# Performance work log

Hardware: AMD Instinct MI355X
Metric: run time of the kernel (lower is better)

Reference implementation:

```python
import math
import jax
import jax.numpy as jnp
from jax import lax

D_MODEL = 1024
BATCH = 4
SEQ = 4096
DEPTH = 4
DEC_BATCH = 8
DEC_SEQ = 64
PAST_LEN = 1024

N_ATT_HEADS = 8
HEAD_DIM = 64
D_ATT = N_ATT_HEADS * HEAD_DIM
D_SSM = D_MODEL - D_ATT
D_MIX = D_ATT + D_SSM
SSM_GROUP = 16
N_SSM_GROUPS = D_SSM // SSM_GROUP
SSM_STATE = 64
D_FF = ((8 * D_MODEL + 3 * 256 - 1) // (3 * 256)) * 256
D_IN = 3 * D_ATT + N_ATT_HEADS + D_SSM
Q_BLOCK = 128
FORGET_BIAS_INIT = 2.0
EPS = 1e-6


def _rmsnorm(x, g):
    x32 = x.astype(jnp.float32)
    y = x32 * lax.rsqrt(jnp.mean(x32 * x32, axis=-1, keepdims=True) + EPS) * g.astype(jnp.float32)
    return y.astype(x.dtype)


def _heads(t):
    b, n, _ = t.shape
    return t.reshape(b, n, N_ATT_HEADS, HEAD_DIM).transpose(0, 2, 1, 3)


def _fox_attention(q, k, v, f_q, f_k, q_pos, k_pos):
    s = jnp.einsum("bhqd,bhkd->bhqk", q, k).astype(jnp.float32) * (HEAD_DIM ** -0.5)
    s = s + f_q[..., :, None] - f_k[..., None, :]
    s = jnp.where(k_pos[None, :] <= q_pos[:, None], s, -jnp.inf)
    p = jax.nn.softmax(s, axis=-1)
    return jnp.einsum("bhqk,bhkd->bhqd", p.astype(v.dtype), v)


def _fox_prompt(q, k, v, logf):
    b, h, s, d = q.shape
    nb = s // Q_BLOCK
    f_cum = jnp.cumsum(logf, axis=-1)
    pos = jnp.arange(s)
    qb = q.reshape(b, h, nb, Q_BLOCK, d).transpose(2, 0, 1, 3, 4)
    fb = f_cum.reshape(b, h, nb, Q_BLOCK).transpose(2, 0, 1, 3)
    pb = pos.reshape(nb, Q_BLOCK)
    out = lax.map(lambda a: _fox_attention(a[0], k, v, a[1], f_cum, a[2], pos), (qb, fb, pb))
    return out.transpose(1, 2, 0, 3, 4).reshape(b, h, s, d)


def _ssm_combine(left, right):
    a_l, b_l = left
    a_r, b_r = right
    return (a_l * a_r, a_r * b_l + b_r)


def _s5_mix(u, p, h0):
    bsz, t, _ = u.shape
    f32 = jnp.float32
    u32 = u.astype(f32).reshape(bsz, t, N_SSM_GROUPS, SSM_GROUP)
    lam = lax.complex(p["ssm_a_re"].astype(f32), p["ssm_a_im"].astype(f32))
    dt = jnp.exp(p["ssm_log_dt"].astype(f32))[:, None]
    a_bar = jnp.exp(lam * dt)
    b_c = lax.complex(p["ssm_b_re"].astype(f32), p["ssm_b_im"].astype(f32))
    b_bar = ((a_bar - 1.0) / lam)[..., None] * b_c
    bu = jnp.einsum("btgm,gpm->btgp", u32.astype(jnp.complex64), b_bar)
    if h0 is not None:
        bu = bu.at[:, 0].add(a_bar[None] * h0)
    a_seq = jnp.broadcast_to(a_bar, bu.shape)
    _, h = lax.associative_scan(_ssm_combine, (a_seq, bu), axis=1)
    c_c = lax.complex(p["ssm_c_re"].astype(f32), p["ssm_c_im"].astype(f32))
    y = jnp.einsum("btgp,gmp->btgm", h, c_c).real
    y = y + p["ssm_d"].astype(f32).reshape(N_SSM_GROUPS, SSM_GROUP) * u32
    z = jax.nn.gelu(y.reshape(bsz, t, D_SSM))
    out = z * jax.nn.sigmoid(z @ p["w_glu"].astype(f32))
    return out.astype(u.dtype), h[:, -1]


def _layer(x, c, p, past):
    bsz, t, _ = x.shape
    mod = jax.nn.silu(c) @ p["w_ada"] + p["b_ada"]
    sh1, sc1, g1, sh2, sc2, g2 = jnp.split(mod[:, None, :], 6, axis=-1)
    hm = _rmsnorm(x, p["g_pre_mix"]) * (1.0 + sc1) + sh1
    proj = hm @ p["w_in"]
    q = _heads(proj[..., :D_ATT])
    k = _heads(proj[..., D_ATT:2 * D_ATT])
    v = _heads(proj[..., 2 * D_ATT:3 * D_ATT])
    gate_logit = proj[..., 3 * D_ATT:3 * D_ATT + N_ATT_HEADS].astype(jnp.float32)
    logf = jax.nn.log_sigmoid(gate_logit + p["b_forget"].astype(jnp.float32)).transpose(0, 2, 1)
    u = proj[..., 3 * D_ATT + N_ATT_HEADS:]
    if past is None:
        att = _fox_prompt(q, k, v, logf)
        h0 = None
    else:
        k_past, v_past, logf_past, h0_re, h0_im = past
        n_past = k_past.shape[2]
        k_all = jnp.concatenate([k_past.astype(k.dtype), k], axis=2)
        v_all = jnp.concatenate([v_past.astype(v.dtype), v], axis=2)
        f_cum = jnp.cumsum(jnp.concatenate([logf_past.astype(jnp.float32), logf], axis=-1), axis=-1)
        att = _fox_attention(q, k_all, v_all, f_cum[..., n_past:], f_cum,
                             n_past + jnp.arange(t), jnp.arange(n_past + t))
        h0 = lax.complex(h0_re.astype(jnp.float32), h0_im.astype(jnp.float32))
    ssm_out, h_last = _s5_mix(u, p, h0)
    mix = jnp.concatenate([att.transpose(0, 2, 1, 3).reshape(bsz, t, D_ATT), ssm_out], axis=-1)
    x = x + g1 * _rmsnorm(mix @ p["w_out"], p["g_post_mix"])
    hf = _rmsnorm(x, p["g_pre_ffn"]) * (1.0 + sc2) + sh2
    f = (jax.nn.silu(hf @ p["w_gate"]) * (hf @ p["w_up"])) @ p["w_down"]
    x = x + g2 * _rmsnorm(f, p["g_post_ffn"])
    return x, (k, v, logf, h_last.real, h_last.imag)


def setup_inputs(seed: int = 0) -> dict:
    key = jax.random.key(seed)
    ks = jax.random.split(key, 32)
    f32 = jnp.float32

    def nrm(k, shape, scale):
        return jax.random.normal(k, shape, f32) * scale

    n_idx = jnp.arange(SSM_STATE, dtype=f32)
    G, P, M = N_SSM_GROUPS, SSM_STATE, SSM_GROUP
    return {
        "x_prompt": nrm(ks[0], (BATCH, SEQ, D_MODEL), 1.0),
        "x_sample": nrm(ks[1], (DEC_BATCH, DEC_SEQ, D_MODEL), 1.0),
        "c_prompt": nrm(ks[2], (BATCH, D_MODEL), 1.0),
        "c_sample": nrm(ks[3], (DEC_BATCH, D_MODEL), 1.0),
        "cache_k": nrm(ks[4], (DEPTH, DEC_BATCH, N_ATT_HEADS, PAST_LEN, HEAD_DIM), 1.0),
        "cache_v": nrm(ks[5], (DEPTH, DEC_BATCH, N_ATT_HEADS, PAST_LEN, HEAD_DIM), 1.0),
        "cache_logf": jax.nn.log_sigmoid(FORGET_BIAS_INIT + nrm(ks[6], (DEPTH, DEC_BATCH, N_ATT_HEADS, PAST_LEN), 0.5)),
        "state_ssm_re": nrm(ks[7], (DEPTH, DEC_BATCH, G, P), 0.5),
        "state_ssm_im": nrm(ks[8], (DEPTH, DEC_BATCH, G, P), 0.5),
        "w_ada": nrm(ks[9], (DEPTH, D_MODEL, 6 * D_MODEL), D_MODEL ** -0.5),
        "b_ada": nrm(ks[10], (DEPTH, 6 * D_MODEL), 0.02),
        "g_pre_mix": 1.0 + nrm(ks[11], (DEPTH, D_MODEL), 0.02),
        "g_post_mix": 1.0 + nrm(ks[12], (DEPTH, D_MODEL), 0.02),
        "g_pre_ffn": 1.0 + nrm(ks[13], (DEPTH, D_MODEL), 0.02),
        "g_post_ffn": 1.0 + nrm(ks[14], (DEPTH, D_MODEL), 0.02),
        "w_in": nrm(ks[15], (DEPTH, D_MODEL, D_IN), D_MODEL ** -0.5),
        "b_forget": FORGET_BIAS_INIT + nrm(ks[16], (DEPTH, N_ATT_HEADS), 0.1),
        "ssm_a_re": -0.5 + nrm(ks[17], (DEPTH, G, P), 0.01),
        "ssm_a_im": math.pi * n_idx + nrm(ks[18], (DEPTH, G, P), 0.01),
        "ssm_log_dt": jax.random.uniform(ks[19], (DEPTH, G), f32, math.log(1e-3), math.log(1e-1)),
        "ssm_b_re": nrm(ks[20], (DEPTH, G, P, M), (2 * M) ** -0.5),
        "ssm_b_im": nrm(ks[21], (DEPTH, G, P, M), (2 * M) ** -0.5),
        "ssm_c_re": nrm(ks[22], (DEPTH, G, M, P), P ** -0.5),
        "ssm_c_im": nrm(ks[23], (DEPTH, G, M, P), P ** -0.5),
        "ssm_d": nrm(ks[24], (DEPTH, D_SSM), 1.0),
        "w_glu": nrm(ks[25], (DEPTH, D_SSM, D_SSM), D_SSM ** -0.5),
        "w_out": nrm(ks[26], (DEPTH, D_MIX, D_MODEL), D_MIX ** -0.5),
        "w_gate": nrm(ks[27], (DEPTH, D_MODEL, D_FF), D_MODEL ** -0.5),
        "w_up": nrm(ks[28], (DEPTH, D_MODEL, D_FF), D_MODEL ** -0.5),
        "w_down": nrm(ks[29], (DEPTH, D_FF, D_MODEL), D_FF ** -0.5),
    }


def reference(x_prompt, x_sample, c_prompt, c_sample, cache_k, cache_v, cache_logf,
              state_ssm_re, state_ssm_im, w_ada, b_ada, g_pre_mix, g_post_mix, g_pre_ffn,
              g_post_ffn, w_in, b_forget, ssm_a_re, ssm_a_im, ssm_log_dt, ssm_b_re, ssm_b_im,
              ssm_c_re, ssm_c_im, ssm_d, w_glu, w_out, w_gate, w_up, w_down):
    yp, ys = x_prompt, x_sample
    kp, vp, lp, rp, ip = [], [], [], [], []
    ks_, vs_, ls_, rs_, is_ = [], [], [], [], []
    for l in range(DEPTH):
        p = {
            "w_ada": w_ada[l], "b_ada": b_ada[l],
            "g_pre_mix": g_pre_mix[l], "g_post_mix": g_post_mix[l],
            "g_pre_ffn": g_pre_ffn[l], "g_post_ffn": g_post_ffn[l],
            "w_in": w_in[l], "b_forget": b_forget[l],
            "ssm_a_re": ssm_a_re[l], "ssm_a_im": ssm_a_im[l], "ssm_log_dt": ssm_log_dt[l],
            "ssm_b_re": ssm_b_re[l], "ssm_b_im": ssm_b_im[l],
            "ssm_c_re": ssm_c_re[l], "ssm_c_im": ssm_c_im[l], "ssm_d": ssm_d[l],
            "w_glu": w_glu[l], "w_out": w_out[l],
            "w_gate": w_gate[l], "w_up": w_up[l], "w_down": w_down[l],
        }
        yp, (k1, v1, l1, r1, i1) = _layer(yp, c_prompt, p, None)
        ys, (k2, v2, l2, r2, i2) = _layer(ys, c_sample, p, (cache_k[l], cache_v[l], cache_logf[l],
                                                            state_ssm_re[l], state_ssm_im[l]))
        kp.append(k1); vp.append(v1); lp.append(l1); rp.append(r1); ip.append(i1)
        ks_.append(k2); vs_.append(v2); ls_.append(l2); rs_.append(r2); is_.append(i2)
    return (yp, ys,
            jnp.stack(kp), jnp.stack(vp), jnp.stack(lp), jnp.stack(rp), jnp.stack(ip),
            jnp.stack(ks_), jnp.stack(vs_), jnp.stack(ls_), jnp.stack(rs_), jnp.stack(is_))
```

## Files before the change

### kernel.hip

```cpp
#include <hip/hip_runtime.h>
#include <hip/hip_cooperative_groups.h>
#include <cstdio>
#include <cstdint>
namespace cg = cooperative_groups;

#define LAS __attribute__((address_space(3)))
typedef unsigned short bf16_t;
typedef short bf16x8 __attribute__((ext_vector_type(8)));
typedef float f32x4 __attribute__((ext_vector_type(4)));
typedef float f32x16 __attribute__((ext_vector_type(16)));
typedef float f32x8 __attribute__((ext_vector_type(8)));
typedef unsigned u32x4 __attribute__((ext_vector_type(4)));
typedef unsigned u32x2 __attribute__((ext_vector_type(2)));

constexpr int DM = 1024, NPR = 16384, NSM = 512, MT = 16896, NL = 4, NH = 8, HD = 64;
constexpr int SEQ = 4096, PAST = 1024, DSEQ = 64, KVS = 1088, DFF = 2816, DIN = 2056;
constexpr int NG = 32, NP = 64, MG = 16, LC = 16, NCH = MT / LC  , CHP = 1280  , UAK = 384;
constexpr float C2 = 0.125f * 1.4426950408889634f, LOG2E = 1.4426950408889634f, EPS = 1e-6f;
constexpr size_t O_YP = 0, O_KP = 17301504, O_VP = 50855936, O_LP = 84410368, O_RP = 84934656, O_IP = 84967424,
                 O_KS = 85000192, O_VS = 86048768, O_LS = 87097344, O_RS = 87113728, O_IS = 87179264, O_END = 87244800;
constexpr size_t MiB = 1u << 20;
constexpr size_t WS_CTL = 1536 * 1024, CTL_BYTES = 16384;
constexpr int LDS_MISC = 131072 + 64;
constexpr size_t WS_MOD = 0, WS_WG = 2 * MiB, WS_A16 = 2 * MiB + 256 * 1024, WS_BIASP = 3 * MiB, WS_BIASS = 3 * MiB + 512 * 1024, WS_KMAX = 2 * MiB + 384 * 1024;
constexpr size_t WS_WIN = 4 * MiB, WS_WV = 16 * MiB, WS_WGLU = 20 * MiB, WS_WOUT = 22 * MiB, WS_WGU = 30 * MiB, WS_WD = 74 * MiB;
constexpr size_t WS_BT3 = 96 * MiB, WS_BT1 = 120 * MiB, WS_HM = 130 * MiB, WS_X = 164 * MiB, WS_F1 = 230 * MiB, WS_MIX = 264 * MiB;
constexpr size_t WS_Q = 298 * MiB, WS_KP = 315 * MiB, WS_VTP = 331 * MiB, WS_KS = 347 * MiB, WS_VTS = 356 * MiB, WS_UA = 365 * MiB,
                 WS_E = 395 * MiB, WS_Z = 415 * MiB, WS_H = 298 * MiB, WS_FS1 = 435 * MiB, WS_FS2 = 443 * MiB, WS_END = 465 * MiB;
constexpr int LDS_BYTES = 151552;
#ifndef PH_MASK
#define PH_MASK 0xffffffffu
#endif
#define PH(k) if (PH_MASK & (1u << (k)))

__device__ __forceinline__ unsigned cvt_pk_bf16(float lo, float hi) { unsigned r; asm volatile("v_cvt_pk_bf16_f32 %0, %1, %2" : "=v"(r) : "v"(lo), "v"(hi)); return r; }
__device__ __forceinline__ bf16_t f2bf(float f) { return (bf16_t)(cvt_pk_bf16(f, 0.f) & 0xffffu); }
__device__ __forceinline__ float bf2f(unsigned short b) { return __uint_as_float(((unsigned)b) << 16); }
__device__ __forceinline__ int opq(int x) { asm volatile("" : "+v"(x)); return x; }
__device__ __forceinline__ float bperm(float v, int srclane) { return __int_as_float(__builtin_amdgcn_ds_bpermute(srclane << 2, __float_as_int(v))); }
__device__ __forceinline__ float dpp_f(float v, const int ctrl) { return v; }
#define DPPADD(v, ctrl) v += __int_as_float(__builtin_amdgcn_update_dpp(0, __float_as_int(v), ctrl, 0xF, 0xF, true))
__device__ __forceinline__ float wave_sum(float v, int ln) {
    (void)ln;
    DPPADD(v, 0xB1);
    DPPADD(v, 0x4E);
    DPPADD(v, 0x141);
    DPPADD(v, 0x140);
    const float r0 = __int_as_float(__builtin_amdgcn_readlane(__float_as_int(v), 0)), r1 = __int_as_float(__builtin_amdgcn_readlane(__float_as_int(v), 16));
    const float r2 = __int_as_float(__builtin_amdgcn_readlane(__float_as_int(v), 32)), r3 = __int_as_float(__builtin_amdgcn_readlane(__float_as_int(v), 48));
    return (r0 + r1) + (r2 + r3);
}
__device__ __forceinline__ float sigm(float x) { return __builtin_amdgcn_rcpf(1.f + __builtin_amdgcn_exp2f(-1.4426950408889634f * x)); }
__device__ __forceinline__ float silu_f(float x) { return x * sigm(x); }
__device__ __forceinline__ float gelu_f(float x) { const float u = 0.7978845608028654f * (x + 0.044715f * x * x * x); return x * sigm(2.f * u); }
__device__ __forceinline__ float logsig(float x) { return fminf(x, 0.f) - log1pf(__expf(-fabsf(x))); }

namespace pg8 {
constexpr int BM = 256, BK = 64, HALF = 128, HTB = HALF * BK * 2, STAGE_BYTES = 8 * HTB, NXCD = 8, WGM = 8;
__host__ __device__ __forceinline__ int lds_byte(int r, int c) { const int st = (r >> 4) * 2 + (c >> 5), rr = r & 15, cc = c & 31, ob = rr * 64 + cc * 2; return st * 1024 + (ob ^ (((ob >> 9) & 1) << 5)); }
__host__ __device__ __forceinline__ void stage_rc(int b, int& R, int& C) { const int st = b / 1024, sb = b % 1024, swz = sb ^ (((sb >> 9) & 1) << 5); R = (st >> 1) * 16 + swz / 64; C = (st & 1) * 32 + (swz % 64) / 2; }
__host__ __device__ __forceinline__ int perm32(int rho) { const int n = rho >> 4, i = rho & 15; return 8 * (i >> 2) + 4 * n + (i & 3); }
struct Unit { int pm, pn, ks, kind, nt; };
struct Gemm { const bf16_t* A; const bf16_t* Bt; int M, N, K, lda, ldb, gdiv; size_t gstrideB; unsigned kcb; const bf16_t* A1; const bf16_t* Bt1; };
struct StaticOrder {
    int nM, nN, nwg, G, c;
    __device__ __forceinline__ void init(int M, int N, int G_, int c_) { nM = M / BM; nN = N / BM; nwg = nM * nN; G = G_; c = c_; }
    __device__ __forceinline__ bool next(int i, Unit& u) const {
        const long L = (long)i * G + c; if (L >= nwg) return false;
        int wgid = (int)L; { const int q = nwg / NXCD, r = nwg % NXCD, xcd = wgid % NXCD, off = wgid / NXCD; wgid = (xcd < r ? xcd * (q + 1) : r * (q + 1) + (xcd - r) * q) + off; }
        const int nig = WGM * nN, gid = wgid / nig, fm = gid * WGM, gsz = (nM - fm) < WGM ? (nM - fm) : WGM;
        u.pm = fm + ((wgid % nig) % gsz); u.pn = (wgid % nig) / gsz; u.ks = 0; u.kind = 0; u.nt = 0; return true;
    }
};
struct SplitOrder {
    int nsub, G, c, S;
    __device__ __forceinline__ void init(int S_, int G_, int c_) { S = S_; nsub = 8 * S_; G = G_; c = c_; }
    __device__ __forceinline__ bool next(int i, Unit& u) const { const int idx = i * G + c; if (idx >= nsub) return false; u.ks = idx % S; const int t = idx / S; u.pn = t & 3; u.pm = 64 + (t >> 2); u.kind = 0; u.nt = 0; return true; }
};
struct VtOrder {
    int idx;
    __device__ __forceinline__ void init(int G_, int c_) { idx = c_ - (G_ - 116); }
    __device__ __forceinline__ bool next(int i, Unit& u) const { if (i != 0 || idx < 0 || idx >= 116) return false; u.pm = idx / 58; u.pn = idx - u.pm * 58; u.ks = 0; u.kind = 0; u.nt = 0; return true; }
};
struct VtSplitOrder {
    int c;
    __device__ __forceinline__ void init(int c_) { c = c_; }
    __device__ __forceinline__ bool next(int i, Unit& u) const { if (i != 0 || c >= 64) return false; const int tile = c >> 2; u.ks = c & 3; u.pm = tile >> 3; u.pn = 58 + (tile & 7); u.kind = 0; u.nt = 0; return true; }
};
struct PhaseAOrder {
    StaticOrder so; int c;
    __device__ __forceinline__ void init(int G_, int c_) { so.init(MT, 1536, G_, c_); c = c_; }
    __device__ __forceinline__ bool next(int i, Unit& u) const {
        Unit t = {0, 0, 0, 0, 0}; bool ok = false;
        if (i <= 1) ok = so.next(i, t);
        int pm = t.pm, pn = t.pn, ks = 0, kind = 0, nt = 0;
        if (i == 1 && !ok) { const int idx = c - 140; ok = idx >= 0 && idx < 116; pm = idx / 58; pn = idx - pm * 58; kind = 1; nt = 16; }
        if (i == 2) { ok = c < 64; const int tile = c >> 2; ks = c & 3; pm = tile >> 3; pn = 58 + (tile & 7); kind = 1; nt = 4; }
        u.pm = pm; u.pn = pn; u.ks = ks; u.kind = kind; u.nt = nt;
        return ok;
    }
};
struct MainSplitOrder {
    StaticOrder so; int c, S, nts;
    __device__ __forceinline__ void init(int G_, int c_, int S_, int nts_) { so.init(NPR, 1024, G_, c_); c = c_; S = S_; nts = nts_; }
    __device__ __forceinline__ bool next(int i, Unit& u) const {
        Unit t = {0, 0, 0, 0, 0}; bool ok = false;
        if (i == 0) ok = so.next(0, t);
        int pm = t.pm, pn = t.pn, ks = 0, nt = 0;
        if (i == 1) { ok = c < 8 * S; ks = c % S; const int tt = c / S; pn = tt & 3; pm = 64 + (tt >> 2); nt = nts; }
        u.pm = pm; u.pn = pn; u.ks = ks; u.kind = 0; u.nt = nt;
        return ok;
    }
};
template <class Epi, class Sched>
__device__ __forceinline__ void gemm_phase(LAS unsigned char* lds, const Gemm g, const Sched& S, const Epi& E, const int wave_id) {
    const int lane = (int)__builtin_amdgcn_mbcnt_hi(~0u, __builtin_amdgcn_mbcnt_lo(~0u, (unsigned)opq(0))), wid = wave_id, tid = wid * 64 + lane, wr = wid >> 2, wc = wid & 3, fr = lane & 15, fq = lane >> 4;
    unsigned voffA[2], voffB[2];
#pragma unroll
    for (int i = 0; i < 2; ++i) { int R, C; stage_rc(tid * 16 + i * 8192, R, C); const int Rb = (R & ~31) + perm32(R & 31);
        voffA[i] = (unsigned)(R * g.lda + C) * 2u; voffB[i] = (unsigned)(Rb * g.ldb + C) * 2u; }
    const unsigned kstep = (unsigned)(BK * 2);
    const unsigned hstepA = (unsigned)HALF * g.lda * 2, hstepB = (unsigned)HALF * g.ldb * 2, tstepA = 2 * hstepA, tstepB = 2 * hstepB;
    const unsigned ldsw = (unsigned)wid * 1024u;
    const int aoff = lds_byte(wr * 64 + fr, fq * 8), boff = lds_byte(wc * 32 + fr, fq * 8);
#define PG8_SA(b, h) (((b) * 2 + (h)) * HTB)
#define PG8_SB(b, h) ((4 + (b) * 2 + (h)) * HTB)
#define PG8_STAGE(bufoff, gbase, voff) do { _Pragma("unroll") for (int _i = 0; _i < 2; ++_i) \
        __builtin_amdgcn_global_load_lds((const unsigned*)((const char*)(gbase) + (voff)[_i]), (LAS unsigned*)(lds + (bufoff) + ldsw + _i * 8192), 16, 0, 0); } while (0)
#define PG8_LDA(dst, b, h) do { _Pragma("unroll") for (int m = 0; m < 4; ++m) _Pragma("unroll") for (int k = 0; k < 2; ++k) dst[m][k] = *(const LAS bf16x8*)(lds + PG8_SA(b, h) + aoff + m * 2048 + k * 1024); } while (0)
#define PG8_LDB(dst, b, h) do { _Pragma("unroll") for (int n = 0; n < 2; ++n) _Pragma("unroll") for (int k = 0; k < 2; ++k) dst[n][k] = *(const LAS bf16x8*)(lds + PG8_SB(b, h) + boff + n * 2048 + k * 1024); } while (0)
#define PG8_MMA(ai, bj, At, Bt) do { __builtin_amdgcn_s_setprio(1); _Pragma("unroll") for (int m = 0; m < 4; ++m) _Pragma("unroll") for (int n = 0; n < 2; ++n) _Pragma("unroll") for (int k = 0; k < 2; ++k) \
        acc[ai][bj][m][n] = __builtin_amdgcn_mfma_f32_16x16x32_bf16(Bt[n][k], At[m][k], acc[ai][bj][m][n], 0, 0, 0); __builtin_amdgcn_s_setprio(0); } while (0)
#define PG8_WAIT_V(n) asm volatile("s_waitcnt vmcnt(" #n ")" ::: "memory")
#define PG8_WAIT_L(n) asm volatile("s_waitcnt lgkmcnt(" #n ")" ::: "memory")
#define PG8_BAR __builtin_amdgcn_s_barrier()
#define PG8_SCHED __builtin_amdgcn_sched_barrier(0)
    Unit cur = {0, 0, 0, 0, 0}, nxt = {0, 0, 0, 0, 0}; int ui = 0;
    if (!S.next(0, cur)) return;
    f32x4 acc[2][2][4][2];
    const float zf = __int_as_float(opq(0)); const f32x4 zero4 = (f32x4){zf, zf, zf, zf};
#pragma unroll
    for (int a = 0; a < 2; ++a)
#pragma unroll
        for (int b = 0; b < 2; ++b)
#pragma unroll
            for (int m = 0; m < 4; ++m)
#pragma unroll
                for (int n = 0; n < 2; ++n) acc[a][b][m][n] = zero4;
    bf16x8 At[4][2], B0[2][2], B1[2][2];
    const char* cA = (const char*)(cur.kind ? g.A1 : g.A) + (size_t)cur.pm * tstepA + (size_t)cur.ks * g.kcb;
    const char* cB = (const char*)(cur.kind ? g.Bt1 : g.Bt) + (size_t)(cur.pm / g.gdiv) * g.gstrideB * 2 + (size_t)cur.pn * tstepB + (size_t)cur.ks * g.kcb;
    int nt = cur.nt ? cur.nt : g.K / BK;
    PG8_STAGE(PG8_SB(0, 0), cB, voffB); PG8_STAGE(PG8_SB(0, 1), cB + hstepB, voffB); PG8_STAGE(PG8_SA(0, 0), cA, voffA); PG8_STAGE(PG8_SA(0, 1), cA + hstepA, voffA);
    if (wr == 1) PG8_BAR;
    PG8_WAIT_V(2); PG8_BAR;
    PG8_STAGE(PG8_SB(1, 0), cB + kstep, voffB); PG8_STAGE(PG8_SA(1, 0), cA + kstep, voffA); PG8_STAGE(PG8_SB(1, 1), cB + hstepB + kstep, voffB);
    PG8_WAIT_V(6); PG8_BAR;
    for (;;) {
        nxt.pm = 0; nxt.pn = 0; nxt.ks = 0; nxt.kind = 0; nxt.nt = 0;
        const bool has_next = S.next(ui + 1, nxt);
        const char* nA = has_next ? (const char*)(nxt.kind ? g.A1 : g.A) + (size_t)nxt.pm * tstepA + (size_t)nxt.ks * g.kcb : cA;
        const char* nB = has_next ? (const char*)(nxt.kind ? g.Bt1 : g.Bt) + (size_t)(nxt.pm / g.gdiv) * g.gstrideB * 2 + (size_t)nxt.pn * tstepB + (size_t)nxt.ks * g.kcb : cB;
#pragma unroll 1
        for (int t = 0; t < nt; t += 2) {
            const bool last = (t == nt - 2);
            const char* a1 = cA + (unsigned)(t + 1) * kstep;
            const char* a2 = last ? nA : cA + (unsigned)(t + 2) * kstep; const char* b2 = last ? nB : cB + (unsigned)(t + 2) * kstep;
            const char* a3 = a2 + kstep; const char* b3 = b2 + kstep;
            PG8_LDB(B0, 0, 0); PG8_LDB(B1, 0, 1); PG8_SCHED; PG8_LDA(At, 0, 0); PG8_STAGE(PG8_SA(1, 1), a1 + hstepA, voffA);
            PG8_WAIT_V(8); PG8_WAIT_L(0); PG8_BAR; PG8_MMA(0, 0, At, B0); PG8_MMA(0, 1, At, B1); PG8_BAR; PG8_SCHED;
            PG8_LDA(At, 0, 1); PG8_STAGE(PG8_SB(0, 0), b2, voffB); PG8_STAGE(PG8_SB(0, 1), b2 + hstepB, voffB); PG8_STAGE(PG8_SA(0, 0), a2, voffA);
            PG8_WAIT_V(8); PG8_WAIT_L(0); PG8_BAR; PG8_MMA(1, 0, At, B0); PG8_MMA(1, 1, At, B1); PG8_BAR; PG8_SCHED;
            PG8_LDB(B0, 1, 0); PG8_LDB(B1, 1, 1); PG8_SCHED; PG8_LDA(At, 1, 0); PG8_STAGE(PG8_SA(0, 1), a2 + hstepA, voffA);
            PG8_WAIT_V(8); PG8_WAIT_L(0); PG8_BAR; PG8_MMA(0, 0, At, B0); PG8_MMA(0, 1, At, B1); PG8_BAR; PG8_SCHED;
            PG8_LDA(At, 1, 1); PG8_STAGE(PG8_SB(1, 0), b3, voffB); PG8_STAGE(PG8_SB(1, 1), b3 + hstepB, voffB); PG8_STAGE(PG8_SA(1, 0), a3, voffA);
// ... 591 lines not shown
    }
}
__device__ __forceinline__ void attn_unit(LAS unsigned char* lds, const bf16_t* Qrow0, int h, int nrows, int qpos0, int NT,
                                          const bf16_t* Kp, const bf16_t* VTp, int vpitch, const float* biasp, const float* kmaxp, bf16_t* Orow0, int tid, int wave, int lane) {
    const int q = lane & 31, hi = lane >> 5;
    const bool active = wave * 32 < nrows;
    bf16x8 qf[4];
#pragma unroll
    for (int ks = 0; ks < 4; ++ks) qf[ks] = active ? *(const bf16x8*)(Qrow0 + (size_t)(wave * 32 + q) * 512 + h * 64 + ks * 16 + hi * 8) : (bf16x8){0, 0, 0, 0, 0, 0, 0, 0};
    f32x16 o0 = {}, o1 = {};
    float lsum = 0.f;
    const int myq = qpos0 + wave * 32 + q;
    const int wq_lo = qpos0 + wave * 32, wq_hi = wq_lo + 31;
    const float bq = active ? biasp[myq] : 0.f;
    const int NS = (NT + 1) >> 1;
    int s_first;
    { float ssq = 0.f;
#pragma unroll
      for (int ks = 0; ks < 4; ++ks)
#pragma unroll
          for (int e = 0; e < 8; ++e) { const float v = __uint_as_float(((unsigned)(unsigned short)qf[ks][e]) << 16); ssq += v * v; }
      ssq += bperm(ssq, lane ^ 32);
      const float wm = wave_max_nonneg(ssq);
      volatile LAS float* qm = (volatile LAS float*)(lds + 131072 + 512);
      volatile LAS int* tst = (volatile LAS int*)(lds + 131072 + 576);
      if (lane == 0) qm[wave] = wm;
      __syncthreads();
      if (wave == 0) {
          float m2 = 0.f;
#pragma unroll
          for (int w = 0; w < 8; ++w) m2 = fmaxf(m2, qm[w]);
          const float QN = sqrtf(m2) * 1.001f;
          bool fail = true;
          if (lane < NT) fail = !(QN * kmaxp[lane] + biasp[64 * lane + 63] - biasp[qpos0] < -160.f);
          const unsigned long long mask = __builtin_amdgcn_ballot_w64(fail);
          const int tfirst = mask ? (int)__builtin_ctzll(mask) : 0;
          if (lane == 0) tst[0] = tfirst >> 1;
      }
      __syncthreads();
      s_first = tst[0]; }
    const int krow = tid >> 3, kch = tid & 7;
    const bf16_t* kg = Kp + (size_t)tid * 8;
    const bf16_t* vg = VTp + (size_t)krow * vpitch + kch * 8;
    const int st_off = krow * AT_ROW + kch * 16;
    const int kap = (q & 19) | ((q & 4) << 1) | ((q & 8) >> 1);
    const int ka_off = kap * AT_ROW + hi * 16, va_off = q * AT_ROW + hi * 16;
    u32x4 kr0, kr1, vr0, vr1; f32x4 br = {0.f, 0.f, 0.f, 0.f};
    { const int tb = 2 * s_first; kr0 = *(const u32x4*)(kg + (size_t)tb * 4096); kr1 = *(const u32x4*)(kg + (size_t)(tb + 1) * 4096); vr0 = *(const u32x4*)(vg + tb * 64); vr1 = *(const u32x4*)(vg + (tb + 1) * 64); if (tid < 32) br = *(const f32x4*)(biasp + tb * 64 + tid * 4); }
    *(LAS u32x4*)(lds + AT_KB + st_off) = kr0; *(LAS u32x4*)(lds + AT_KB + AT_TILE + st_off) = kr1;
    *(LAS u32x4*)(lds + AT_VB + st_off) = vr0; *(LAS u32x4*)(lds + AT_VB + AT_TILE + st_off) = vr1; if (tid < 32) *(LAS f32x4*)(lds + AT_BB + tid * 16) = br;
    __syncthreads();
    for (int sidx = s_first; sidx < NS; ++sidx) {
        const int buf = (sidx - s_first) & 1, t0 = 2 * sidx;
        const bool more = sidx + 1 < NS;
        if (more) { kr0 = *(const u32x4*)(kg + (size_t)(t0 + 2) * 4096); kr1 = *(const u32x4*)(kg + (size_t)(t0 + 3) * 4096); vr0 = *(const u32x4*)(vg + (t0 + 2) * 64); vr1 = *(const u32x4*)(vg + (t0 + 3) * 64);
            if (tid < 32) br = *(const f32x4*)(biasp + (t0 + 2) * 64 + tid * 4); }
        if (active) {
            const LAS unsigned char* Kb = lds + AT_KB + buf * 2 * AT_TILE;
            const LAS unsigned char* Vb = lds + AT_VB + buf * 2 * AT_TILE;
            const LAS float* Bb = (const LAS float*)(lds + AT_BB + buf * 512);
            if (t0 * 64 <= wq_hi) attn_tile(Kb, Vb, Bb, qf, o0, o1, lsum, bq, myq, t0 * 64, t0 * 64 + 63 > wq_lo, ka_off, va_off, hi);
            if ((t0 + 1) * 64 <= wq_hi) attn_tile(Kb + AT_TILE, Vb + AT_TILE, Bb + 64, qf, o0, o1, lsum, bq, myq, (t0 + 1) * 64, (t0 + 1) * 64 + 63 > wq_lo, ka_off, va_off, hi);
        }
        if (more) { const int nb = buf ^ 1;
            *(LAS u32x4*)(lds + AT_KB + nb * 2 * AT_TILE + st_off) = kr0; *(LAS u32x4*)(lds + AT_KB + nb * 2 * AT_TILE + AT_TILE + st_off) = kr1;
            *(LAS u32x4*)(lds + AT_VB + nb * 2 * AT_TILE + st_off) = vr0; *(LAS u32x4*)(lds + AT_VB + nb * 2 * AT_TILE + AT_TILE + st_off) = vr1;
            if (tid < 32) *(LAS f32x4*)(lds + AT_BB + nb * 512 + tid * 16) = br; }
        __syncthreads();
    }
    if (active) {
        lsum += bperm(lsum, lane ^ 32);
        const float inv = 1.f / lsum;
        bf16_t* orow = Orow0 + (size_t)(wave * 32 + q) * 1024 + h * 64;
#pragma unroll
        for (int i = 0; i < 4; ++i) { u32x2 w0, w1;
            w0.x = cvt_pk_bf16(o0[4 * i] * inv, o0[4 * i + 1] * inv); w0.y = cvt_pk_bf16(o0[4 * i + 2] * inv, o0[4 * i + 3] * inv);
            w1.x = cvt_pk_bf16(o1[4 * i] * inv, o1[4 * i + 1] * inv); w1.y = cvt_pk_bf16(o1[4 * i + 2] * inv, o1[4 * i + 3] * inv);
            *(u32x2*)(orow + 8 * i + 4 * hi) = w0; *(u32x2*)(orow + 32 + 8 * i + 4 * hi) = w1; }
    }
}
__device__ __forceinline__ void attn_phase(const Args& a, int l, LAS unsigned char* lds, int tid, int wave, int lane) {
    const bf16_t* Q = (const bf16_t*)(a.ws + WS_Q); bf16_t* MIX = (bf16_t*)(a.ws + WS_MIX);
    unsigned* ctr = (unsigned*)(a.ws + WS_CTL) + 3600 + 64 * l;
    volatile LAS unsigned* slot = (volatile LAS unsigned*)(lds + 131072 + 256);
    for (;;) {
        if (tid == 0) slot[0] = __hip_atomic_fetch_add(ctr, 1u, __ATOMIC_RELAXED, __HIP_MEMORY_SCOPE_AGENT);
        __syncthreads();
        const int idx = (int)slot[0];
        __syncthreads();
        if (idx >= 576) break;
        if (idx < 512) { const int qb = 15 - (idx >> 5), bh = idx & 31, b = bh >> 3, h = bh & 7; const size_t row0 = (size_t)b * 4096 + qb * 256;
            attn_unit(lds, Q + row0 * 512, h, 256, qb * 256, 4 * qb + 4, (const bf16_t*)(a.ws + WS_KP) + (size_t)bh * 4096 * 64, (const bf16_t*)(a.ws + WS_VTP) + (size_t)bh * 64 * 4096, 4096,
                      (const float*)(a.ws + WS_BIASP) + (size_t)bh * 4096, (const float*)(a.ws + WS_KMAX) + bh * 64, MIX + row0 * 1024, tid, wave, lane); }
        else { const int sidx = idx - 512, b = sidx >> 3, h = sidx & 7;
            attn_unit(lds, Q + (size_t)(NPR + b * 64) * 512, h, 64, PAST, 17, (const bf16_t*)(a.ws + WS_KS) + (size_t)sidx * KVS * 64, (const bf16_t*)(a.ws + WS_VTS) + (size_t)sidx * 64 * KVS, KVS,
                      (const float*)(a.ws + WS_BIASS) + (size_t)sidx * KVS, (const float*)(a.ws + WS_KMAX) + (32 + sidx) * 64, MIX + (size_t)(NPR + b * 64) * 1024, tid, wave, lane); }
    }
}

#define XB_TMO      128
#define XB_XCNT(j)  (256  + 64 * (j))
#define XB_XSUB(j)  (1280 + 64 * (j))
#define XB_XGEN(j)  (2304 + 64 * (j))
#define XB_TOP      3328
#define XB_TOPGEN   3392
#define XCD_BAR_WORDS 3456
#define XB_SPIN_CAP (1u << 18)
__device__ __forceinline__ unsigned xb_ld(unsigned* p)              { return __hip_atomic_load(p, __ATOMIC_RELAXED, __HIP_MEMORY_SCOPE_AGENT); }
__device__ __forceinline__ unsigned xb_add(unsigned* p, unsigned v) { return __hip_atomic_fetch_add(p, v, __ATOMIC_RELAXED, __HIP_MEMORY_SCOPE_AGENT); }
__device__ __forceinline__ unsigned xb_xcc_id() { return (unsigned)__builtin_amdgcn_s_getreg((3 << 11) | 20) & 0xFu; }
#define XB_SPIN(cond, bar) do { unsigned _sp = 0; while (cond) { __builtin_amdgcn_s_sleep(1); \
    if ((++_sp & 255u) == 0u) { if (xb_ld(&(bar)[XB_TMO])) break; if (_sp > XB_SPIN_CAP) { atomicAdd(&(bar)[XB_TMO], 1u); break; } } } } while (0)
__device__ __forceinline__ void xcd_barrier_complete(unsigned* bar, unsigned x, unsigned G, unsigned& nloc, unsigned& nx) {
    unsigned sum, cnt, mine, sp = 0u;
    for (;;) {
        sum = 0u; cnt = 0u; mine = 0u;
#pragma unroll
        for (unsigned j = 0; j < 16; ++j) { const unsigned c = xb_ld(&bar[XB_XCNT(j)]); sum += c; cnt += (c > 0u) ? 1u : 0u; mine = (j == x) ? c : mine; }
        if (sum == G) break;
        __builtin_amdgcn_s_sleep(1);
        if ((++sp & 255u) == 0u) { if (xb_ld(&bar[XB_TMO])) break; if (sp > XB_SPIN_CAP) { atomicAdd(&bar[XB_TMO], 1u); break; } }
    }
    nloc = mine > 0u ? mine : 1u; nx = cnt > 0u ? cnt : 1u;
}
__device__ __forceinline__ void xcd_barrier(unsigned* bar, volatile LAS unsigned* st, bool leader, unsigned G) {
    asm volatile("s_waitcnt vmcnt(0)" ::: "memory");
    __syncthreads();
    if (leader) {
        const unsigned x = xb_xcc_id();
        __builtin_amdgcn_s_waitcnt(0);
        unsigned nloc = st[0], nx = st[1];
        if (nloc == 0u) { xcd_barrier_complete(bar, x, G, nloc, nx); st[0] = nloc; st[1] = nx; }
        const unsigned old = xb_add(&bar[XB_XSUB(x)], 1u);
        const unsigned gen = old / nloc;
        if (old + 1u == (gen + 1u) * nloc) {
            __builtin_amdgcn_fence(__ATOMIC_RELEASE, "agent");
            asm volatile("s_waitcnt vmcnt(0)" ::: "memory");
            const unsigned og = xb_add(&bar[XB_TOP], 1u);
            const unsigned tg = og / nx;
            if (og + 1u == (tg + 1u) * nx) xb_add(&bar[XB_TOPGEN], 1u);
            else XB_SPIN(xb_ld(&bar[XB_TOPGEN]) == tg, bar);
            __builtin_amdgcn_fence(__ATOMIC_ACQUIRE, "agent");
            xb_add(&bar[XB_XGEN(x)], 1u);
            asm volatile("s_waitcnt vmcnt(0)" ::: "memory");
        } else {
            XB_SPIN(xb_ld(&bar[XB_XGEN(x)]) == gen, bar);
            __builtin_amdgcn_fence(__ATOMIC_ACQUIRE, "agent");
            asm volatile("s_waitcnt vmcnt(0)" ::: "memory");
        }
    }
    __syncthreads();
}

#undef INP
#define INP(i) (al.in[i])
typedef const __attribute__((address_space(4))) unsigned char* kptr_t;
__device__ __forceinline__ kptr_t opq_k(kptr_t p) { asm volatile("" : "+s"(p)); return p; }
__device__ __forceinline__ Args load_args(kptr_t kp) {
    typedef const __attribute__((address_space(4))) unsigned long long* q_t; q_t q = (q_t)kp; Args r;
#pragma unroll
    for (int i = 0; i < 30; ++i) r.in[i] = (const float*)q[i];
    r.out = (float*)q[30]; r.ws = (unsigned char*)q[31]; return r;
}
#define FRESH() const Args al = load_args(opq_k((kptr_t)__builtin_amdgcn_kernarg_segment_ptr())); unsigned char* ws = al.ws; \
    const int G = __builtin_amdgcn_readfirstlane(opq((int)gridDim.x)); const int NGW = G * 8; (void)NGW; \
    const int wave = __builtin_amdgcn_readfirstlane(opq(wave0)); const int c = __builtin_amdgcn_readfirstlane(opq((int)blockIdx.x)); const int gw = c * 8 + wave; \
    float* MOD = (float*)(ws + WS_MOD); float* X = (float*)(ws + WS_X); bf16_t* HM = (bf16_t*)(ws + WS_HM); bf16_t* F1 = (bf16_t*)(ws + WS_F1); bf16_t* MIX = (bf16_t*)(ws + WS_MIX); \
    (void)MOD; (void)X; (void)HM; (void)F1; (void)MIX; (void)gw;
#define LAYER_BODY(l) { \
        { FRESH(); PH(5) cumsum_items(al, l, lds, tid, wave, lane, c, G); } \
        PH(6) { FRESH(); pg8::Gemm g{HM, (const bf16_t*)(ws + WS_WIN) + (size_t)l * 1536 * 1024, MT, 1536, 1024, 1024, 1024, 1 << 20, 0, 512u, (const bf16_t*)(ws + WS_WV) + (size_t)l * 512 * 1024, HM}; \
          pg8::PhaseAOrder S; S.init(G, c); \
          EpiA E{EpiIn{(bf16_t*)(ws + WS_Q), (bf16_t*)(ws + WS_KP), (bf16_t*)(ws + WS_KS), (bf16_t*)(ws + WS_UA), al.out, l}, EpiVT{(bf16_t*)(ws + WS_VTP), (bf16_t*)(ws + WS_VTS), al.out, l, lds}, EpiVtPart{(float*)(ws + WS_F1)}}; \
          pg8::gemm_phase(lds, g, S, E, wave); } \
        GSYNC(); \
        PH(8) { FRESH(); pg8::Gemm g{(const bf16_t*)(ws + WS_UA), (const bf16_t*)(ws + WS_BT1) + (size_t)l * 32 * 128 * 256, NG * CHP, 256, 256, UAK, 256, 5, (size_t)128 * 256, 0u}; \
          pg8::StaticOrder S; S.init(NG * CHP, 256, G, c); \
          EpiE E{(float*)(ws + WS_E)}; \
          pg8::gemm_phase(lds, g, S, E, wave); } \
        { FRESH(); if (c >= 160) vt_finalize(al, l, lane, (c - 160) * 8 + wave, (G - 160) * 8); } \
        GSYNC(); \
        { FRESH(); PH(9) ssm_scan(al, l, lds, wave, lane, c, G); kmax_items(al, lane, gw, NGW); } \
        GSYNC(); \
        PH(10) { FRESH(); pg8::Gemm g{(const bf16_t*)(ws + WS_UA), (const bf16_t*)(ws + WS_BT3) + (size_t)l * 32 * 256 * UAK, NG * CHP, 256, UAK, UAK, UAK, 5, (size_t)256 * UAK, 0u}; \
          pg8::StaticOrder S; S.init(NG * CHP, 256, G, c); \
          EpiZ E{(bf16_t*)(ws + WS_Z)}; \
          pg8::gemm_phase(lds, g, S, E, wave); } \
        GSYNC(); \
        PH(11) { FRESH(); pg8::Gemm g{(const bf16_t*)(ws + WS_Z), (const bf16_t*)(ws + WS_WGLU) + (size_t)l * 512 * 512, MT, 512, 512, 512, 512, 1 << 20, 0, 0u}; \
          pg8::StaticOrder S; S.init(MT, 512, G, c); \
          EpiGlu E{(const bf16_t*)(ws + WS_Z), MIX}; \
          pg8::gemm_phase(lds, g, S, E, wave); } \
        __syncthreads(); \
        { FRESH(); PH(12) attn_phase(al, l, lds, tid, wave, lane); } \
        GSYNC(); \
        PH(13) { FRESH(); pg8::Gemm g{MIX, (const bf16_t*)(ws + WS_WOUT) + (size_t)l * 1024 * 1024, MT, 1024, 1024, 1024, 1024, 1 << 20, 0, 256u}; \
          pg8::MainSplitOrder S; S.init(G, c, 8, 2); \
          EpiMS E{EpiPlain{F1, 1024}, EpiAtomic{(float*)(ws + WS_Q)}}; \
          pg8::gemm_phase(lds, g, S, E, wave); } \
        GSYNC(); \
        { FRESH(); const float* modl = MOD + (size_t)l * 12 * 6144; \
          PH(14) rowpass<8>(INP(0), INP(1), l == 0 ? (const bf16_t*)nullptr : (const bf16_t*)X, F1, (const float*)(ws + WS_Q), 8, modl + 2 * 1024, INP(12) + l * 1024, nullptr, (bf16_t*)X, \
                INP(13) + l * 1024, modl + 4 * 1024, modl + 3 * 1024, HM, nullptr, nullptr, al.out, 0, lane, gw, NGW); } \
        GSYNC(); \
        PH(15) { FRESH(); pg8::Gemm g{HM, (const bf16_t*)(ws + WS_WGU) + (size_t)l * 5632 * 1024, MT, 5632, 1024, 1024, 1024, 1 << 20, 0, 0u}; \
          pg8::StaticOrder S; S.init(MT, 5632, G, c); \
          EpiSwi E{(bf16_t*)(ws + WS_H)}; \
          pg8::gemm_phase(lds, g, S, E, wave); } \
        GSYNC(); \
        PH(16) { FRESH(); pg8::Gemm g{(const bf16_t*)(ws + WS_H), (const bf16_t*)(ws + WS_WD) + (size_t)l * 1024 * DFF, MT, 1024, DFF, DFF, DFF, 1 << 20, 0, 512u}; \
          pg8::MainSplitOrder S; S.init(G, c, 11, 4); \
          EpiMS E{EpiPlain{F1, 1024}, EpiAtomic{(float*)(ws + WS_FS2)}}; \
          pg8::gemm_phase(lds, g, S, E, wave); } \
        GSYNC(); \
        if (l + 1 < NL) { \
            { FRESH(); const float* modl = MOD + (size_t)l * 12 * 6144; const float* modn = MOD + (size_t)(l + 1) * 12 * 6144; \
              PH(17) rowpass<11>(INP(0), INP(1), (const bf16_t*)X, F1, (const float*)(ws + WS_FS2), 11, modl + 5 * 1024, INP(14) + l * 1024, nullptr, (bf16_t*)X, INP(11) + (l + 1) * 1024, modn + 1024, modn, HM, \
                    (const float*)(ws + WS_WG) + (size_t)(l + 1) * 8 * 1024, INP(16) + (l + 1) * 8, al.out, l + 1, lane, gw, NGW); \
              PH(1) cache_convert(al, l + 1, lds, wave, lane, gw, NGW); } \
            GSYNC(); \
        } else { \
            FRESH(); const float* modl = MOD + (size_t)l * 12 * 6144; \
            PH(18) rowpass<11>(INP(0), INP(1), (const bf16_t*)X, F1, (const float*)(ws + WS_FS2), 11, modl + 5 * 1024, INP(14) + l * 1024, al.out, nullptr, nullptr, nullptr, nullptr, nullptr, nullptr, nullptr, al.out, 0, lane, gw, NGW); \
        } \
    }
__global__ void __launch_bounds__(512, 2) mega(Args a) {
    extern __shared__ __attribute__((aligned(16))) unsigned char lds_raw[];
    LAS unsigned char* lds = (LAS unsigned char*)lds_raw;
    cg::grid_group grid = cg::this_grid();
    const int wave0 = __builtin_amdgcn_readfirstlane((int)threadIdx.x >> 6);
#define GSYNC() do { const Args alb = load_args(opq_k((kptr_t)__builtin_amdgcn_kernarg_segment_ptr())); \
        const int ln_ = (int)__builtin_amdgcn_mbcnt_hi(~0u, __builtin_amdgcn_mbcnt_lo(~0u, (unsigned)opq(0))); \
        xcd_barrier((unsigned*)(alb.ws + WS_CTL), (volatile LAS unsigned*)(lds + LDS_MISC), wave0 == 0 && ln_ == 0, (unsigned)gridDim.x); } while (0)
    if (threadIdx.x < 2) ((volatile LAS unsigned*)(lds + LDS_MISC))[threadIdx.x] = 0u;
    if (threadIdx.x == 0) (void)xb_add((unsigned*)(a.ws + WS_CTL) + XB_XCNT(xb_xcc_id()), 1u);
    __syncthreads();
#define lane ((int)__builtin_amdgcn_mbcnt_hi(~0u, __builtin_amdgcn_mbcnt_lo(~0u, (unsigned)opq(0))))
#define tid (wave * 64 + lane)

    { FRESH();
      PH(0) p0_weights(al, lds, wave, lane, gw, NGW);
      PH(1) cache_convert(al, 0, lds, wave, lane, gw, NGW);
      __syncthreads();
      PH(2) p0_adaln(al, lds, tid, wave, lane, c, G);
      PH(3) p0_ssm(al, lds, tid, (c + 128) % G, G); }
    grid.sync();
    { FRESH();
      PH(4) rowpass<0>(INP(0), INP(1), nullptr, nullptr, nullptr, 0, nullptr, nullptr, nullptr, nullptr, INP(11), MOD + 1024, MOD, HM, (const float*)(ws + WS_WG), INP(16), al.out, 0, lane, gw, NGW); }
    GSYNC();

    LAYER_BODY(0)
    LAYER_BODY(1)
    LAYER_BODY(2)
    LAYER_BODY(3)
}
#undef tid
#undef lane

extern "C" void kernel_launch(void* const* d_in, const int* in_sizes, int n_in, void* d_out, int out_size, void* d_ws, size_t ws_size, hipStream_t stream) {
    static int grid = 0;
    if (grid == 0) {
        if (n_in != 30 || (size_t)out_size != O_END || ws_size < WS_END) { fprintf(stderr, "kernel_launch: unexpected sizes n_in %d out %d ws %zu\n", n_in, out_size, ws_size); grid = -1; return; }
        int dev = 0, cus = 0, per_cu = 0;
        hipGetDevice(&dev); hipDeviceGetAttribute(&cus, hipDeviceAttributeMultiprocessorCount, dev);
        hipFuncSetAttribute((const void*)mega, hipFuncAttributeMaxDynamicSharedMemorySize, LDS_BYTES);
        hipOccupancyMaxActiveBlocksPerMultiprocessor(&per_cu, (const void*)mega, 512, LDS_BYTES);
        if (per_cu < 1) { fprintf(stderr, "kernel_launch: occupancy query reports %d blocks per CU\n", per_cu); grid = -1; return; }
        if (cus != 256) { fprintf(stderr, "kernel_launch: this build's static unit orders need 256 CUs (found %d)\n", cus); grid = -1; return; }
        grid = cus;
    }
    if (grid < 0) return;
    if (hipMemsetAsync((char*)d_ws + WS_CTL, 0, CTL_BYTES, stream) != hipSuccess) { fprintf(stderr, "kernel_launch: memset failed\n"); return; }
    Args a{};
    for (int i = 0; i < 30; ++i) a.in[i] = (const float*)d_in[i];
    a.out = (float*)d_out; a.ws = (unsigned char*)d_ws;
    void* args[] = {&a};
    hipError_t e = hipLaunchCooperativeKernel((const void*)mega, dim3(grid), dim3(512), args, LDS_BYTES, stream);
    if (e != hipSuccess) fprintf(stderr, "cooperative launch failed: %s (grid %d)\n", hipGetErrorString(e), grid);
}
```

Before: 2.752 ms.

## Run S5 chain on a block subset with sub-barriers, overlapping attention on the rest

Moves kmax and V-transpose finalisation into their own grid-wide phase. The S5 pipeline (E GEMM, scan, Z GEMM, GLU GEMM) then runs only on the first 80 blocks, which sync through a separate barrier counter region, while the remaining blocks go straight into attention. This replaces two full-grid barriers with subset barriers so the SSM and attention work can overlap instead of serialising. The cost is that the S5 GEMMs now get fewer blocks, and an extra grid sync is added. An unused sub_barrier helper with a spin timeout is also added.

```diff
diff --git a/kernel.hip b/kernel.hip
--- a/kernel.hip
+++ b/kernel.hip
@@ -20,7 +20,7 @@
 constexpr size_t O_YP = 0, O_KP = 17301504, O_VP = 50855936, O_LP = 84410368, O_RP = 84934656, O_IP = 84967424,
                  O_KS = 85000192, O_VS = 86048768, O_LS = 87097344, O_RS = 87113728, O_IS = 87179264, O_END = 87244800;
 constexpr size_t MiB = 1u << 20;
-constexpr size_t WS_CTL = 1536 * 1024, CTL_BYTES = 16384;
+constexpr size_t WS_CTL = 1536 * 1024, CTL_BYTES = 32768;
 constexpr int LDS_MISC = 131072 + 64;
 constexpr size_t WS_MOD = 0, WS_WG = 2 * MiB, WS_A16 = 2 * MiB + 256 * 1024, WS_BIASP = 3 * MiB, WS_BIASS = 3 * MiB + 512 * 1024, WS_KMAX = 2 * MiB + 384 * 1024;
 constexpr size_t WS_WIN = 4 * MiB, WS_WV = 16 * MiB, WS_WGLU = 20 * MiB, WS_WOUT = 22 * MiB, WS_WGU = 30 * MiB, WS_WD = 74 * MiB;
@@ -918,6 +918,21 @@
     __syncthreads();
 }
 
+constexpr int NS5 = 80, CW_SUB = 3520;
+__device__ __forceinline__ void sub_barrier(unsigned* ctr, unsigned target, bool leader) {
+    asm volatile("s_waitcnt vmcnt(0)" ::: "memory");
+    __syncthreads();
+    if (leader) {
+        __builtin_amdgcn_fence(__ATOMIC_RELEASE, "agent");
+        asm volatile("s_waitcnt vmcnt(0)" ::: "memory");
+        (void)xb_add(ctr, 1u);
+        unsigned sp = 0u;
+        while (xb_ld(ctr) < target) { __builtin_amdgcn_s_sleep(1); if (++sp > (1u << 22)) break; }
+        __builtin_amdgcn_fence(__ATOMIC_ACQUIRE, "agent");
+        asm volatile("s_waitcnt vmcnt(0)" ::: "memory");
+    }
+    __syncthreads();
+}
 #undef INP
 #define INP(i) (al.in[i])
 typedef const __attribute__((address_space(4))) unsigned char* kptr_t;
@@ -940,24 +955,27 @@
           EpiA E{EpiIn{(bf16_t*)(ws + WS_Q), (bf16_t*)(ws + WS_KP), (bf16_t*)(ws + WS_KS), (bf16_t*)(ws + WS_UA), al.out, l}, EpiVT{(bf16_t*)(ws + WS_VTP), (bf16_t*)(ws + WS_VTS), al.out, l, lds}, EpiVtPart{(float*)(ws + WS_F1)}}; \
           pg8::gemm_phase(lds, g, S, E, wave); } \
         GSYNC(); \
+        { FRESH(); kmax_items(al, lane, gw, NGW); vt_finalize(al, l, lane, gw, NGW); } \
+        GSYNC(); \
+        if (INS5) { \
         PH(8) { FRESH(); pg8::Gemm g{(const bf16_t*)(ws + WS_UA), (const bf16_t*)(ws + WS_BT1) + (size_t)l * 32 * 128 * 256, NG * CHP, 256, 256, UAK, 256, 5, (size_t)128 * 256, 0u}; \
-          pg8::StaticOrder S; S.init(NG * CHP, 256, G, c); \
+          pg8::StaticOrder S; S.init(NG * CHP, 256, NS5, c); \
           EpiE E{(float*)(ws + WS_E)}; \
           pg8::gemm_phase(lds, g, S, E, wave); } \
-        { FRESH(); if (c >= 160) vt_finalize(al, l, lane, (c - 160) * 8 + wave, (G - 160) * 8); } \
-        GSYNC(); \
-        { FRESH(); PH(9) ssm_scan(al, l, lds, wave, lane, c, G); kmax_items(al, lane, gw, NGW); } \
-        GSYNC(); \
+        SUBBAR((l) * 3 + 1); \
+        { FRESH(); PH(9) ssm_scan(al, l, lds, wave, lane, c, NS5); } \
+        SUBBAR((l) * 3 + 2); \
         PH(10) { FRESH(); pg8::Gemm g{(const bf16_t*)(ws + WS_UA), (const bf16_t*)(ws + WS_BT3) + (size_t)l * 32 * 256 * UAK, NG * CHP, 256, UAK, UAK, UAK, 5, (size_t)256 * UAK, 0u}; \
-          pg8::StaticOrder S; S.init(NG * CHP, 256, G, c); \
+          pg8::StaticOrder S; S.init(NG * CHP, 256, NS5, c); \
           EpiZ E{(bf16_t*)(ws + WS_Z)}; \
           pg8::gemm_phase(lds, g, S, E, wave); } \
-        GSYNC(); \
+        SUBBAR((l) * 3 + 3); \
         PH(11) { FRESH(); pg8::Gemm g{(const bf16_t*)(ws + WS_Z), (const bf16_t*)(ws + WS_WGLU) + (size_t)l * 512 * 512, MT, 512, 512, 512, 512, 1 << 20, 0, 0u}; \
-          pg8::StaticOrder S; S.init(MT, 512, G, c); \
+          pg8::StaticOrder S; S.init(MT, 512, NS5, c); \
           EpiGlu E{(const bf16_t*)(ws + WS_Z), MIX}; \
           pg8::gemm_phase(lds, g, S, E, wave); } \
         __syncthreads(); \
+        } \
         { FRESH(); PH(12) attn_phase(al, l, lds, tid, wave, lane); } \
         GSYNC(); \
         PH(13) { FRESH(); pg8::Gemm g{MIX, (const bf16_t*)(ws + WS_WOUT) + (size_t)l * 1024 * 1024, MT, 1024, 1024, 1024, 1024, 1 << 20, 0, 256u}; \
@@ -998,8 +1016,13 @@
 #define GSYNC() do { const Args alb = load_args(opq_k((kptr_t)__builtin_amdgcn_kernarg_segment_ptr())); \
         const int ln_ = (int)__builtin_amdgcn_mbcnt_hi(~0u, __builtin_amdgcn_mbcnt_lo(~0u, (unsigned)opq(0))); \
         xcd_barrier((unsigned*)(alb.ws + WS_CTL), (volatile LAS unsigned*)(lds + LDS_MISC), wave0 == 0 && ln_ == 0, (unsigned)gridDim.x); } while (0)
-    if (threadIdx.x < 2) ((volatile LAS unsigned*)(lds + LDS_MISC))[threadIdx.x] = 0u;
+#define SUBBAR(seq) do { const Args alb = load_args(opq_k((kptr_t)__builtin_amdgcn_kernarg_segment_ptr())); \
+        const int ln_ = (int)__builtin_amdgcn_mbcnt_hi(~0u, __builtin_amdgcn_mbcnt_lo(~0u, (unsigned)opq(0))); \
+        xcd_barrier((unsigned*)(alb.ws + WS_CTL) + 4096, (volatile LAS unsigned*)(lds + LDS_MISC + 16), wave0 == 0 && ln_ == 0, (unsigned)NS5); } while (0)
+#define INS5 (__builtin_amdgcn_readfirstlane(opq((int)blockIdx.x)) < NS5)
+    if (threadIdx.x < 8) ((volatile LAS unsigned*)(lds + LDS_MISC))[threadIdx.x] = 0u;
     if (threadIdx.x == 0) (void)xb_add((unsigned*)(a.ws + WS_CTL) + XB_XCNT(xb_xcc_id()), 1u);
+    if (threadIdx.x == 0 && blockIdx.x < NS5) (void)xb_add((unsigned*)(a.ws + WS_CTL) + 4096 + XB_XCNT(xb_xcc_id()), 1u);
     __syncthreads();
 #define lane ((int)__builtin_amdgcn_mbcnt_hi(~0u, __builtin_amdgcn_mbcnt_lo(~0u, (unsigned)opq(0))))
 #define tid (wave * 64 + lane)
```

Measured after the change: 2.717 ms. Within noise of the previous version (-1.3%).
